# Optimization experiments

Hardware: AMD Instinct MI355X
Metric: run time of the kernel (lower is better)

## Reference

```python
import math
import jax, jax.numpy as jnp
from jax import lax
import numpy as np

D_MODEL = 2048
BATCH = 16
SEQ = 256
DEPTH = 2
DEC_BATCH = 8
DEC_SEQ = 1024
PAST_LEN = 256

GRID_W = 64
EPS = 1e-6
HY_CH = 512
HY_ORDER = 2
HY_SHORT = 3
HY_BANDS = 16
HY_EMB = 1 + 2 * HY_BANDS
HY_FF = 64
HY_FAST_DECAY = 0.3
HY_SLOW_DECAY = 1.5
HY_TARGET = 1e-2
HY_W3_STD = 0.1 * HY_FF ** -0.5
HY_IN = 3 * HY_CH
GLA_HEADS = 4
GLA_DK = 64
GLA_DV = 128
GLA_LOWRANK = 16
GLA_TAU = 16.0
GLA_CHUNK = 64
GLA_QK = GLA_HEADS * GLA_DK
GLA_VW = GLA_HEADS * GLA_DV
GLA_IN = 2 * GLA_QK + 2 * GLA_VW + 2 * GLA_LOWRANK
MLA_HEADS = 8
MLA_Q_RANK = 384
MLA_KV_RANK = 256
MLA_NOPE = 128
MLA_ROPE = 64
MLA_V = 128
MLA_IN = MLA_Q_RANK + MLA_KV_RANK + MLA_ROPE
ROPE_THETA = 10000.0
Q_BLOCK = 128
D_IN = HY_IN + GLA_IN + MLA_IN
MIX_W = HY_CH + GLA_VW + MLA_HEADS * MLA_V
D_FF = -(-8 * D_MODEL // (3 * 256)) * 256


def _split(t, sizes):
    pts = [int(p) for p in np.cumsum(sizes)[:-1]]
    return jnp.split(t, pts, axis=-1)


def rms_norm(x, g):
    xf = x.astype(jnp.float32)
    y = xf * lax.rsqrt(jnp.mean(xf * xf, axis=-1, keepdims=True) + EPS)
    return (y * g.astype(jnp.float32)).astype(x.dtype)


def short_conv(u, w, b):
    L = u.shape[1]
    p = HY_SHORT // 2
    up = jnp.pad(u, ((0, 0), (p, p), (0, 0)))
    return sum(up[:, i:i + L] * w[i] for i in range(HY_SHORT)) + b


def hyena_filters(L, w1, b1, freq, w2, b2, w3):
    t = jnp.linspace(0.0, 1.0, L, dtype=jnp.float32)[:, None]
    w = 2.0 * math.pi * jnp.arange(L, dtype=jnp.float32)[:, None] / L
    f = jnp.linspace(1e-4, HY_BANDS - 1, HY_BANDS, dtype=jnp.float32)
    z = jnp.concatenate([t, jnp.cos(f * w), -jnp.sin(f * w)], axis=-1)
    h = jnp.sin(freq[0] * (z @ w1 + b1))
    h = jnp.sin(freq[1] * (h @ w2 + b2))
    h = (h @ w3).astype(jnp.float32).reshape(L, 2, HY_ORDER, HY_CH)
    min_decay = math.log(HY_TARGET) / HY_SLOW_DECAY
    max_decay = math.log(HY_TARGET) / HY_FAST_DECAY
    delta = jnp.abs(jnp.linspace(min_decay, max_decay, HY_CH, dtype=jnp.float32))
    h = h * jnp.exp(-t[:, :, None, None] * delta)
    k_fwd, k_bwd = h[:, 0], h[:, 1]
    zero = jnp.zeros((1, HY_ORDER, HY_CH), jnp.float32)
    return jnp.concatenate([k_fwd, zero, k_bwd[1:][::-1]], axis=0)


def hyena_mixer(u, conv_w, conv_b, w1, b1, freq, w2, b2, w3, skip):
    L = u.shape[1]
    uc = short_conv(u, conv_w, conv_b).astype(jnp.float32)
    v, x1, x2 = jnp.split(uc, 3, axis=-1)
    k_f = jnp.fft.rfft(hyena_filters(L, w1, b1, freq, w2, b2, w3), n=2 * L, axis=0)
    z = v
    for o, gate in enumerate((x1, x2)):
        z_f = jnp.fft.rfft(z, n=2 * L, axis=1)
        conv = jnp.fft.irfft(z_f * k_f[:, o], n=2 * L, axis=1)[:, :L]
        z = gate * (conv + z * skip[o].astype(jnp.float32))
    return z.astype(u.dtype)


def gla_chunked(q, k, v, log_a, s0):
    B, H, L, dk = q.shape
    dv = v.shape[-1]
    n = L // GLA_CHUNK
    def chunks(t):
        return t.reshape(B, H, n, GLA_CHUNK, t.shape[-1])
    q, k, v, log_a = chunks(q), chunks(k), chunks(v), chunks(log_a)
    cum = jnp.cumsum(log_a, axis=3)
    total = cum[:, :, :, -1]
    q_dec = q * jnp.exp(cum)
    k_inv = k * jnp.exp(-cum)
    k_end = k * jnp.exp(total[:, :, :, None] - cum)
    mask = jnp.tril(jnp.ones((GLA_CHUNK, GLA_CHUNK), dtype=bool))
    att = jnp.where(mask, jnp.einsum('bhncd,bhnsd->bhncs', q_dec, k_inv), 0.0)
    o_intra = jnp.einsum('bhncs,bhnse->bhnce', att, v)
    kv_chunk = jnp.einsum('bhncd,bhnce->bhnde', k_end, v)
    def step(s, inp):
        qd, dec, kvc = inp
        o = jnp.einsum('bhcd,bhde->bhce', qd, s)
        return dec[..., None] * s + kvc, o
    xs = (jnp.moveaxis(q_dec, 2, 0), jnp.moveaxis(jnp.exp(total), 2, 0), jnp.moveaxis(kv_chunk, 2, 0))
    s_fin, o_inter = lax.scan(step, s0, xs)
    o = o_intra + jnp.moveaxis(o_inter, 0, 2)
    return o.reshape(B, H, L, dv), s_fin


def gla_mixer(u, s0f, s0b, wa_f, ba_f, wa_b, ba_b, norm_g):
    B, L, _ = u.shape
    q, k, v, g, af, ab = _split(u, (GLA_QK, GLA_QK, GLA_VW, GLA_VW, GLA_LOWRANK, GLA_LOWRANK))
    def heads(t, d):
        return t.reshape(B, L, GLA_HEADS, d).transpose(0, 2, 1, 3).astype(jnp.float32)
    q = heads(q, GLA_DK) * GLA_DK ** -0.5
    k = heads(k, GLA_DK)
    v = heads(v, GLA_DV)
    la_f = heads(jax.nn.log_sigmoid((af @ wa_f + ba_f).astype(jnp.float32)), GLA_DK) / GLA_TAU
    la_b = heads(jax.nn.log_sigmoid((ab @ wa_b + ba_b).astype(jnp.float32)), GLA_DK) / GLA_TAU
    o_f, s_f = gla_chunked(q, k, v, la_f, s0f.astype(jnp.float32))
    def flip(t):
        return t[:, :, ::-1]
    o_b, s_b = gla_chunked(flip(q), flip(k), flip(v), flip(la_b), s0b.astype(jnp.float32))
    o = rms_norm(o_f + flip(o_b), norm_g)
    o = o.transpose(0, 2, 1, 3).reshape(B, L, GLA_VW) * jax.nn.silu(g.astype(jnp.float32))
    return o.astype(u.dtype), s_f, s_b


def axial_rope(x):
    L = x.shape[1]
    rows = L // GRID_W
    row = jnp.repeat(jnp.arange(rows), GRID_W)
    col = jnp.tile(jnp.arange(GRID_W), rows)
    half = MLA_ROPE // 2
    inv = ROPE_THETA ** (-jnp.arange(0, half, 2, dtype=jnp.float32) / half)
    extra = (1,) * (x.ndim - 3)
    def rot(xa, pos):
        ang = (pos.astype(jnp.float32)[:, None] * inv).reshape((L,) + extra + (half // 2,))
        cos, sin = jnp.cos(ang), jnp.sin(ang)
        x1, x2 = jnp.split(xa.astype(jnp.float32), 2, axis=-1)
        return jnp.concatenate([x1 * cos - x2 * sin, x1 * sin + x2 * cos], axis=-1)
    return jnp.concatenate([rot(x[..., :half], row), rot(x[..., half:], col)], axis=-1).astype(x.dtype)


def mla_attend(q_nope, q_rope, k_nope, k_rope, v):
    B, Lq, H, _ = q_nope.shape
    nb = Lq // Q_BLOCK
    scale = (MLA_NOPE + MLA_ROPE) ** -0.5
    def blocks(t):
        return jnp.moveaxis(t.reshape((B, nb, Q_BLOCK) + t.shape[2:]), 1, 0)
    def one_block(qs):
        qn, qr = qs
        s = jnp.einsum('bqhd,bkhd->bhqk', qn, k_nope) + jnp.einsum('bqhd,bkd->bhqk', qr, k_rope)
        p = jax.nn.softmax(s.astype(jnp.float32) * scale, axis=-1).astype(v.dtype)
        return jnp.einsum('bhqk,bkhd->bqhd', p, v)
    out = lax.map(one_block, (blocks(q_nope), blocks(q_rope)))
    return jnp.moveaxis(out, 0, 1).reshape(B, Lq, H * MLA_V)


def mla_mixer(u, q_norm, w_uq, kv_norm, w_ukv, ctx=None):
    B, L, _ = u.shape
    cq, ckv, krope = _split(u, (MLA_Q_RANK, MLA_KV_RANK, MLA_ROPE))
    q = (rms_norm(cq, q_norm) @ w_uq).reshape(B, L, MLA_HEADS, MLA_NOPE + MLA_ROPE)
    q_nope, q_rope = q[..., :MLA_NOPE], q[..., MLA_NOPE:]
    ckv = rms_norm(ckv, kv_norm)
    if ctx is None:
        keys_ckv, keys_rope = ckv, krope
    else:
        ctx_ckv, ctx_krope = ctx
        q_rope = axial_rope(q_rope)
        keys_ckv = jnp.concatenate([ckv, ctx_ckv.astype(ckv.dtype)], axis=1)
        keys_rope = jnp.concatenate([axial_rope(krope), ctx_krope.astype(krope.dtype)], axis=1)
    Lk = keys_ckv.shape[1]
    kv = (keys_ckv @ w_ukv).reshape(B, Lk, MLA_HEADS, MLA_NOPE + MLA_V)
    k_nope, v = kv[..., :MLA_NOPE], kv[..., MLA_NOPE:]
    return mla_attend(q_nope, q_rope, k_nope, keys_rope, v), ckv, krope


def trunk_layer(x, mod, lp, ctx=None):
    B = x.shape[0]
    sh1, sc1, g1, sh2, sc2, g2 = [m[:, None] for m in jnp.split(mod, 6, axis=-1)]
    h = rms_norm(x, lp['ln_mix']) * (1.0 + sc1) + sh1
    u_hy, u_gla, u_mla = _split(h @ lp['w_in'], (HY_IN, GLA_IN, MLA_IN))
    y_hy = hyena_mixer(u_hy, lp['hy_conv_w'], lp['hy_conv_b'], lp['hy_filt_w1'], lp['hy_filt_b1'],
                       lp['hy_filt_freq'], lp['hy_filt_w2'], lp['hy_filt_b2'], lp['hy_filt_w3'], lp['hy_skip'])
    if ctx is None:
        s0 = jnp.zeros((B, GLA_HEADS, GLA_DK, GLA_DV), jnp.float32)
        s0f, s0b, mla_ctx = s0, s0, None
    else:
        ctx_ckv, ctx_krope, s0f, s0b = ctx
        mla_ctx = (ctx_ckv, ctx_krope)
    y_gla, s_f, s_b = gla_mixer(u_gla, s0f, s0b, lp['gla_wa_f'], lp['gla_ba_f'], lp['gla_wa_b'],
                                lp['gla_ba_b'], lp['gla_norm'])
    y_mla, ckv, krope = mla_mixer(u_mla, lp['mla_q_norm'], lp['mla_w_uq'], lp['mla_kv_norm'],
                                  lp['mla_w_ukv'], mla_ctx)
    y = jnp.concatenate([y_hy, y_gla.astype(y_hy.dtype), y_mla.astype(y_hy.dtype)], axis=-1) @ lp['w_out']
    x = x + g1 * y
    h = rms_norm(x, lp['ln_ffn']) * (1.0 + sc2) + sh2
    gate, up = jnp.split(h @ lp['w_ffn_in'], 2, axis=-1)
    x = x + g2 * ((jax.nn.silu(gate) * up) @ lp['w_ffn_out'])
    return x, ((ckv, krope, s_f, s_b) if ctx is None else None)


def setup_inputs(seed: int = 0) -> dict:
    key = jax.random.key(seed)
    ks = iter(jax.random.split(key, 48))
    def nrm(shape, s):
        return jax.random.normal(next(ks), shape, jnp.float32) * s
    def gain(shape):
        return 1.0 + nrm(shape, 0.02)
    return {
        'x_prompt': nrm((BATCH, SEQ, D_MODEL), 1.0),
        'x_sample': nrm((DEC_BATCH, DEC_SEQ, D_MODEL), 1.0),
        'cache_mla_ckv': nrm((DEC_BATCH, DEPTH, PAST_LEN, MLA_KV_RANK), 1.0),
        'cache_mla_krope': nrm((DEC_BATCH, DEPTH, PAST_LEN, MLA_ROPE), 1.0),
        'state_gla_fwd': nrm((DEC_BATCH, DEPTH, GLA_HEADS, GLA_DK, GLA_DV), 2.0),
        'state_gla_bwd': nrm((DEC_BATCH, DEPTH, GLA_HEADS, GLA_DK, GLA_DV), 2.0),
        'c': nrm((DEC_BATCH, D_MODEL), 1.0),
        'c_ctx': nrm((D_MODEL,), 1.0),
        'w_mod': nrm((DEPTH, D_MODEL, 6 * D_MODEL), 0.5 * D_MODEL ** -0.5),
# ... rest of the reference not shown
```

## Files before the change

### kernel.hip

```cpp
#include <hip/hip_runtime.h>
#include <hip/hip_cooperative_groups.h>
#include <cstdio>
#include <cstdint>
namespace cg = cooperative_groups;
#ifndef REP_ATTN
#define REP_ATTN 1
#endif
#ifndef REP_GLA
#define REP_GLA 1
#endif
#ifndef REP_HY
#define REP_HY 1
#endif
#ifndef REP_P0
#define REP_P0 1
#endif

#define LAS __attribute__((address_space(3)))
typedef unsigned short bf16_t;
typedef short bf16x8 __attribute__((ext_vector_type(8)));
typedef short s16x4 __attribute__((ext_vector_type(4)));
typedef float f32x4 __attribute__((ext_vector_type(4)));
typedef float f32x2 __attribute__((ext_vector_type(2)));
typedef float f32x16 __attribute__((ext_vector_type(16)));
typedef unsigned u32x4 __attribute__((ext_vector_type(4)));
typedef unsigned u32x2 __attribute__((ext_vector_type(2)));

constexpr int DM = 2048, MC = 4096, ML = 8192, MT = MC + ML;
constexpr int NMOD = 6 * DM;
constexpr int DFF = 5632;
constexpr int NT_ = 2304, NN_ = 1792;
constexpr int MKV = MT + 2048;
constexpr float EPS = 1e-6f;
constexpr int UN_Q = 0, UN_K = 256, UN_G = 512, UN_CQ = 1024, UN_CKV = 1408, UN_KR = 1664, UN_AF = 1728, UN_AB = 1744;
constexpr int UT_HY = 0, UT_GK = 1536, UT_GV = 1792;
constexpr size_t O_Y = 0, O_CKV = (size_t)MT * DM, O_KR = O_CKV + 2097152, O_GF = O_KR + 524288, O_GB = O_GF + 1048576;

constexpr size_t al(size_t x) { return (x + 255) & ~(size_t)255; }
constexpr size_t WS_MOD = 0;
constexpr size_t WS_WINT = al(WS_MOD + 2 * 9 * NMOD * 4);
constexpr size_t WS_WINN = al(WS_WINT + (size_t)2 * NT_ * DM * 2);
constexpr size_t WS_WUQ = al(WS_WINN + (size_t)2 * NN_ * DM * 2);
constexpr size_t WS_WUK = al(WS_WUQ + (size_t)2 * 1536 * 384 * 2);
constexpr size_t WS_WUV = al(WS_WUK + (size_t)2 * 1024 * 256 * 2);
constexpr size_t WS_WOUT = al(WS_WUV + (size_t)2 * 1024 * 256 * 2);
constexpr size_t WS_WF1 = al(WS_WOUT + (size_t)2 * DM * DM * 2);
constexpr size_t WS_WF2 = al(WS_WF1 + (size_t)2 * 2 * DFF * DM * 2);
constexpr size_t WS_HF = al(WS_WF2 + (size_t)2 * DM * DFF * 2);
constexpr size_t HF_L = (size_t)2 * 512 * 512 + (size_t)2 * 512 * 2048;
constexpr size_t WS_XN = al(WS_HF + 2 * HF_L * 2);
constexpr size_t WS_CKVN = al(WS_XN + (size_t)MT * DM * 2);
constexpr size_t WS_KRB = al(WS_CKVN + (size_t)2 * MKV * 256 * 2);
constexpr size_t WS_YMIX = al(WS_KRB + (size_t)2 * MKV * 64 * 2);
constexpr size_t WS_X1 = al(WS_YMIX + (size_t)MT * DM * 2);
constexpr size_t WS_X2 = al(WS_X1 + (size_t)MT * DM * 4);
constexpr size_t WS_UT = al(WS_X2 + (size_t)MT * DM * 4);
constexpr size_t WS_UN = al(WS_UT + (size_t)NT_ * MT * 2);
constexpr size_t WS_CQN = al(WS_UN + (size_t)MT * NN_ * 2);
constexpr size_t WS_Q = al(WS_CQN + (size_t)MT * 384 * 2);
constexpr size_t WS_KN = al(WS_Q + (size_t)MT * 1536 * 2);
constexpr size_t WS_VT = al(WS_KN + (size_t)MKV * 1024 * 2);
constexpr size_t WS_OF = al(WS_VT + (size_t)1024 * MKV * 2);
constexpr size_t WS_OB = al(WS_OF + (size_t)MT * 512 * 4);
constexpr size_t WS_MIXEND = al(WS_OB + (size_t)MT * 512 * 4);
constexpr size_t WS_H = WS_UT;
constexpr size_t WS_END = WS_MIXEND;
static_assert(WS_H + (size_t)MT * DFF * 2 <= WS_MIXEND, "H overlay fits");

constexpr int LDS_BYTES = 147456;

__device__ __forceinline__ float bf2f(bf16_t v) { return __uint_as_float((unsigned)v << 16); }
__device__ __forceinline__ unsigned f2bf(float f) { unsigned u = __float_as_uint(f); return (u + 0x7fffu + ((u >> 16) & 1u)) >> 16; }
__device__ __forceinline__ unsigned pk2(float lo, float hi) { return f2bf(lo) | (f2bf(hi) << 16); }
__device__ __forceinline__ float lo16(unsigned w) { return __uint_as_float(w << 16); }
__device__ __forceinline__ float hi16(unsigned w) { return __uint_as_float(w & 0xffff0000u); }
__device__ __forceinline__ float wave_sum(float v) {
#pragma unroll
    for (int o = 1; o < 64; o <<= 1) v += __shfl_xor(v, o);
    return v;
}
__device__ __forceinline__ float sin_turns(float t) { return __builtin_amdgcn_sinf(t); }
__device__ __forceinline__ float cos_turns(float t) { return __builtin_amdgcn_cosf(t); }
__device__ __forceinline__ float sin_rad(float x) { float t = x * 0.15915494309189535f; t -= floorf(t); return __builtin_amdgcn_sinf(t); }
__device__ __forceinline__ float siluf(float x) { return x / (1.f + __expf(-x)); }

namespace pg8 {
constexpr int BM = 256, BK = 64, HALF = 128, HTB = HALF * BK * 2, STAGE_BYTES = 8 * HTB, NXCD = 8, WGM = 8;
__host__ __device__ __forceinline__ int lds_byte(int r, int c) { const int st = (r >> 4) * 2 + (c >> 5), rr = r & 15, cc = c & 31, ob = rr * 64 + cc * 2; return st * 1024 + (ob ^ (((ob >> 9) & 1) << 5)); }
__host__ __device__ __forceinline__ void stage_rc(int b, int& R, int& C) { const int st = b / 1024, sb = b % 1024, swz = sb ^ (((sb >> 9) & 1) << 5); R = (st >> 1) * 16 + swz / 64; C = (st & 1) * 32 + (swz % 64) / 2; }
__host__ __device__ __forceinline__ int perm32(int rho) { const int n = rho >> 4, i = rho & 15; return 8 * (i >> 2) + 4 * n + (i & 3); }

struct Unit { int pm, pn, gi; };
struct Gemms { const bf16_t* A0; const bf16_t* B0; const bf16_t* A1; const bf16_t* B1; int K; };

struct MultiOrder {
    int nM0, nN0, nM1, nN1, n0, nwg, G, c;
    __device__ __forceinline__ void init(int G_, int c_, int M0, int N0, int M1, int N1) { G = G_; c = c_; nM0 = M0 / BM; nN0 = N0 / BM; nM1 = M1 / BM; nN1 = N1 / BM; n0 = nM0 * nN0; nwg = n0 + nM1 * nN1; }
    __device__ __forceinline__ bool next(int i, Unit& u) const {
        const long L = (long)i * G + c; if (L >= nwg) return false;
        int wgid = (int)L; { const int q = nwg / NXCD, r = nwg % NXCD, xcd = wgid % NXCD, o = wgid / NXCD; wgid = (xcd < r ? xcd * (q + 1) : r * (q + 1) + (xcd - r) * q) + o; }
        const int s = wgid >= n0 ? 1 : 0;
        const int loc = wgid - (s ? n0 : 0);
        const int nm = s ? nM1 : nM0, nn = s ? nN1 : nN0;
        const int nig = WGM * nn, gid = loc / nig, fm = gid * WGM, gsz = (nm - fm) < WGM ? (nm - fm) : WGM;
        u.pm = fm + ((loc % nig) % gsz); u.pn = (loc % nig) / gsz; u.gi = s; return true;
    }
};

__device__ __forceinline__ unsigned cvt_pk_bf16(float lo, float hi) { unsigned r; asm volatile("v_cvt_pk_bf16_f32 %0, %1, %2" : "=v"(r) : "v"(lo), "v"(hi)); return r; }

struct EpiStore {
    static constexpr bool PERM = true;
    bf16_t* O0; bf16_t* O1; int ld0, ld1;
    __device__ __forceinline__ void operator()(const f32x4 (&acc)[2][2][4][2], const Unit& u, int wr, int wc, int fr, int fq) const {
        bf16_t* base = u.gi >= 1 ? O1 : O0; const int ld = u.gi >= 1 ? ld1 : ld0;
        const int row0 = u.pm * BM + wr * 64 + fr, col0 = u.pn * BM + wc * 32 + 8 * fq;
#pragma unroll
        for (int ai = 0; ai < 2; ++ai)
#pragma unroll
            for (int m = 0; m < 4; ++m) { bf16_t* rowp = base + (size_t)(row0 + ai * HALF + m * 16) * ld + col0;
#pragma unroll
                for (int bj = 0; bj < 2; ++bj) { const f32x4 v0 = acc[ai][bj][m][0], v1 = acc[ai][bj][m][1];
                    u32x4 w; w.x = cvt_pk_bf16(v0[0], v0[1]); w.y = cvt_pk_bf16(v0[2], v0[3]); w.z = cvt_pk_bf16(v1[0], v1[1]); w.w = cvt_pk_bf16(v1[2], v1[3]);
                    *(u32x4*)(rowp + bj * HALF) = w; } }
    }
};
struct EpiSwiGLU {
    static constexpr bool PERM = true;
    bf16_t* O;
    __device__ __forceinline__ void operator()(const f32x4 (&acc)[2][2][4][2], const Unit& u, int wr, int wc, int fr, int fq) const {
        const int row0 = u.pm * BM + wr * 64 + fr, col0 = u.pn * HALF + wc * 32 + 8 * fq;
#pragma unroll
        for (int ai = 0; ai < 2; ++ai)
#pragma unroll
            for (int m = 0; m < 4; ++m) { bf16_t* rowp = O + (size_t)(row0 + ai * HALF + m * 16) * DFF + col0;
                float h[8];
#pragma unroll
                for (int n = 0; n < 2; ++n)
#pragma unroll
                    for (int e = 0; e < 4; ++e) { const float g = acc[ai][0][m][n][e], up = acc[ai][1][m][n][e]; h[n * 4 + e] = g * __builtin_amdgcn_rcpf(1.f + __expf(-g)) * up; }
                u32x4 w; w.x = cvt_pk_bf16(h[0], h[1]); w.y = cvt_pk_bf16(h[2], h[3]); w.z = cvt_pk_bf16(h[4], h[5]); w.w = cvt_pk_bf16(h[6], h[7]);
                *(u32x4*)rowp = w; }
    }
};
struct EpiResGate {
    static constexpr bool PERM = false;
    const float* base0; const float* base1; int split; float* out; const float* mod; int goff;
    __device__ __forceinline__ void operator()(const f32x4 (&acc)[2][2][4][2], const Unit& u, int wr, int wc, int fr, int fq) const {
        const int r9 = u.pm < 16 ? 8 : ((u.pm - 16) >> 2);
// ... 28 lines not shown
    const size_t kstep = (size_t)(BK * 2);
    const size_t hstep = (size_t)HALF * K * 2;
    const size_t tstep = 2 * hstep;
    const unsigned ldsw = (unsigned)wid * 1024u;
    const int aoff = lds_byte(wr * 64 + fr, fq * 8), boff = lds_byte(wc * 32 + fr, fq * 8);
#define PG8_SA(b, h) (((b) * 2 + (h)) * HTB)
#define PG8_SB(b, h) ((4 + (b) * 2 + (h)) * HTB)
#define PG8_STAGE(bufoff, gbase, voff) do { _Pragma("unroll") for (int _i = 0; _i < 2; ++_i) \
        __builtin_amdgcn_global_load_lds((const unsigned*)((const char*)(gbase) + (voff)[_i]), (LAS unsigned*)(lds + (bufoff) + ldsw + _i * 8192), 16, 0, 0); } while (0)
#define PG8_LDA(dst, b, h) do { _Pragma("unroll") for (int m = 0; m < 4; ++m) _Pragma("unroll") for (int k = 0; k < 2; ++k) dst[m][k] = *(const LAS bf16x8*)(lds + PG8_SA(b, h) + aoff + m * 2048 + k * 1024); } while (0)
#define PG8_LDB(dst, b, h) do { _Pragma("unroll") for (int n = 0; n < 2; ++n) _Pragma("unroll") for (int k = 0; k < 2; ++k) dst[n][k] = *(const LAS bf16x8*)(lds + PG8_SB(b, h) + boff + n * 2048 + k * 1024); } while (0)
#define PG8_MMA(ai, bj, At, Bt) do { __builtin_amdgcn_s_setprio(1); _Pragma("unroll") for (int m = 0; m < 4; ++m) _Pragma("unroll") for (int n = 0; n < 2; ++n) _Pragma("unroll") for (int k = 0; k < 2; ++k) \
        acc[ai][bj][m][n] = __builtin_amdgcn_mfma_f32_16x16x32_bf16(Bt[n][k], At[m][k], acc[ai][bj][m][n], 0, 0, 0); __builtin_amdgcn_s_setprio(0); } while (0)
#define PG8_WAIT_V(n) asm volatile("s_waitcnt vmcnt(" #n ")" ::: "memory")
#define PG8_WAIT_L(n) asm volatile("s_waitcnt lgkmcnt(" #n ")" ::: "memory")
#define PG8_BAR __builtin_amdgcn_s_barrier()
#define PG8_SCHED __builtin_amdgcn_sched_barrier(0)
#define PG8_ABASE(u) ((const char*)((u).gi >= 1 ? g.A1 : g.A0) + (size_t)(u).pm * tstep)
#define PG8_BBASE(u) ((const char*)((u).gi >= 1 ? g.B1 : g.B0) + (size_t)(u).pn * tstep)
    Unit cur, nxt; int ui = 0;
    if (!S.next(0, cur)) return;
    f32x4 acc[2][2][4][2];
#pragma unroll
    for (int a = 0; a < 2; ++a)
#pragma unroll
        for (int b = 0; b < 2; ++b)
#pragma unroll
            for (int m = 0; m < 4; ++m)
#pragma unroll
                for (int n = 0; n < 2; ++n) acc[a][b][m][n] = (f32x4){0.f, 0.f, 0.f, 0.f};
    bf16x8 At[4][2], B0[2][2], B1[2][2];
    const char* cA = PG8_ABASE(cur); const char* cB = PG8_BBASE(cur);
    PG8_STAGE(PG8_SB(0, 0), cB, voffB); PG8_STAGE(PG8_SB(0, 1), cB + hstep, voffB); PG8_STAGE(PG8_SA(0, 0), cA, voffA); PG8_STAGE(PG8_SA(0, 1), cA + hstep, voffA);
    if (wr == 1) PG8_BAR;
    PG8_WAIT_V(2); PG8_BAR;
    PG8_STAGE(PG8_SB(1, 0), cB + kstep, voffB); PG8_STAGE(PG8_SA(1, 0), cA + kstep, voffA); PG8_STAGE(PG8_SB(1, 1), cB + hstep + kstep, voffB);
    PG8_WAIT_V(6); PG8_BAR;
    for (;;) {
        const bool has_next = S.next(ui + 1, nxt);
        const char* nA = has_next ? PG8_ABASE(nxt) : cA; const char* nB = has_next ? PG8_BBASE(nxt) : cB;
        for (int t = 0; t < nt; t += 2) {
            const bool last = (t == nt - 2);
            const char* a1 = cA + (size_t)(t + 1) * kstep;
            const char* a2 = last ? nA : cA + (size_t)(t + 2) * kstep; const char* b2 = last ? nB : cB + (size_t)(t + 2) * kstep;
            const char* a3 = a2 + kstep; const char* b3 = b2 + kstep;
            PG8_LDB(B0, 0, 0); PG8_LDB(B1, 0, 1); PG8_SCHED; PG8_LDA(At, 0, 0); PG8_STAGE(PG8_SA(1, 1), a1 + hstep, voffA);
            PG8_WAIT_V(8); PG8_WAIT_L(0); PG8_BAR; PG8_MMA(0, 0, At, B0); PG8_MMA(0, 1, At, B1); PG8_BAR; PG8_SCHED;
            PG8_LDA(At, 0, 1); PG8_STAGE(PG8_SB(0, 0), b2, voffB); PG8_STAGE(PG8_SB(0, 1), b2 + hstep, voffB); PG8_STAGE(PG8_SA(0, 0), a2, voffA);
            PG8_WAIT_V(8); PG8_WAIT_L(0); PG8_BAR; PG8_MMA(1, 0, At, B0); PG8_MMA(1, 1, At, B1); PG8_BAR; PG8_SCHED;
            PG8_LDB(B0, 1, 0); PG8_LDB(B1, 1, 1); PG8_SCHED; PG8_LDA(At, 1, 0); PG8_STAGE(PG8_SA(0, 1), a2 + hstep, voffA);
            PG8_WAIT_V(8); PG8_WAIT_L(0); PG8_BAR; PG8_MMA(0, 0, At, B0); PG8_MMA(0, 1, At, B1); PG8_BAR; PG8_SCHED;
            PG8_LDA(At, 1, 1); PG8_STAGE(PG8_SB(1, 0), b3, voffB); PG8_STAGE(PG8_SB(1, 1), b3 + hstep, voffB); PG8_STAGE(PG8_SA(1, 0), a3, voffA);
            PG8_WAIT_V(8); PG8_WAIT_L(0); PG8_BAR; PG8_MMA(1, 0, At, B0); PG8_MMA(1, 1, At, B1); PG8_BAR; PG8_SCHED;
        }
        if (wr == 0) PG8_BAR;
        E(acc, cur, wr, wc, fr, fq);
        if (!has_next) break;
#pragma unroll
        for (int a = 0; a < 2; ++a)
#pragma unroll
            for (int b = 0; b < 2; ++b)
#pragma unroll
                for (int m = 0; m < 4; ++m)
#pragma unroll
                    for (int n = 0; n < 2; ++n) acc[a][b][m][n] = (f32x4){0.f, 0.f, 0.f, 0.f};
        cur = nxt; cA = nA; cB = nB; ++ui;
        if (wr == 1) PG8_BAR;
    }
    PG8_WAIT_V(0);
    PG8_BAR;
#undef PG8_SA
#undef PG8_SB
#undef PG8_STAGE
#undef PG8_LDA
#undef PG8_LDB
#undef PG8_MMA
#undef PG8_WAIT_V
#undef PG8_WAIT_L
#undef PG8_BAR
#undef PG8_SCHED
#undef PG8_ABASE
#undef PG8_BBASE
}
}

struct Args { const float* in[35]; float* out; unsigned char* ws; int pad0, pad1; };
enum { I_XP = 0, I_XS, I_CCKV, I_CKR, I_SGF, I_SGB, I_C, I_CCTX, I_WMOD, I_BMOD, I_LNMIX, I_WIN, I_HCW, I_HCB, I_HW1, I_HB1, I_HFREQ, I_HW2, I_HB2, I_HW3, I_HSKIP,
       I_WAF, I_BAF, I_WAB, I_BAB, I_GNORM, I_QNORM, I_WUQ, I_KVNORM, I_WUKV, I_WOUT, I_LNFFN, I_WF1, I_WF2, I_LNFIN };

struct Frame {
    LAS unsigned char* lds;
    int G, bid;
    const float* const* in; float* out; unsigned char* ws;
};
struct Ids { int tid, lane, wave; };
__device__ __forceinline__ Ids get_ids() { int t = threadIdx.x; asm volatile("" : "+v"(t)); Ids r; r.tid = t; r.lane = t & 63; r.wave = __builtin_amdgcn_readfirstlane(t >> 6); return r; }
#define WSP(T, off) ((T*)(F.ws + (off)))

__device__ __forceinline__ void transpose_item(const float* W, int ldn, int k0, int n0, bf16_t* WT, int ldk, int row0, LAS float* scr, int lane) {
    float v[32];
#pragma unroll
    for (int i = 0; i < 32; ++i) { const int kk = 2 * i + (lane >> 5); v[i] = W[(size_t)(k0 + kk) * ldn + n0 + (lane & 31)]; }
#pragma unroll
    for (int i = 0; i < 32; ++i) { const int kk = 2 * i + (lane >> 5); scr[kk * 33 + (lane & 31)] = v[i]; }
    asm volatile("s_waitcnt lgkmcnt(0)" ::: "memory");
    const int c = lane & 7;
#pragma unroll
    for (int j = 0; j < 4; ++j) { const int n = (lane >> 3) + 8 * j; const LAS float* s = scr + (8 * c) * 33 + n;
        u32x4 o; o.x = pk2(s[0 * 33], s[1 * 33]); o.y = pk2(s[2 * 33], s[3 * 33]); o.z = pk2(s[4 * 33], s[5 * 33]); o.w = pk2(s[6 * 33], s[7 * 33]);
        *(u32x4*)(WT + (size_t)(row0 + n) * ldk + k0 + 8 * c) = o; }
    asm volatile("s_waitcnt lgkmcnt(0)" ::: "memory");
}

__device__ __forceinline__ void p0_weights(Frame& F) {
    const Ids I = get_ids();
    LAS float* scr = (LAS float*)(F.lds + I.wave * 16384);
    const int gw = F.bid * 8 + I.wave, NGW = F.G * 8;
    constexpr int I_IN = 32 * 119, I_UQ = 6 * 48, I_UKV = 4 * 64, I_OUT = 32 * 64, I_F1 = 32 * 352, I_F2 = 88 * 64, I_L = I_IN + I_UQ + I_UKV + I_OUT + I_F1 + I_F2;
    for (int it = gw; it < 2 * I_L; it += NGW) {
        const int l = it / I_L; int r = it % I_L;
        if (r < I_IN) {
            const int kb = r / 119, nb = r % 119, n0 = nb * 32; const float* W = F.in[I_WIN] + (size_t)l * DM * 3808;
            bf16_t* WT = WSP(bf16_t, WS_WINT) + (size_t)l * NT_ * DM; bf16_t* WN = WSP(bf16_t, WS_WINN) + (size_t)l * NN_ * DM;
            if (n0 < 1536) transpose_item(W, 3808, kb * 64, n0, WT, DM, n0, scr, I.lane);
            else if (n0 < 1792) transpose_item(W, 3808, kb * 64, n0, WN, DM, UN_Q + (n0 - 1536), scr, I.lane);
            else if (n0 < 2048) { transpose_item(W, 3808, kb * 64, n0, WT, DM, UT_GK + (n0 - 1792), scr, I.lane); transpose_item(W, 3808, kb * 64, n0, WN, DM, UN_K + (n0 - 1792), scr, I.lane); }
            else if (n0 < 2560) transpose_item(W, 3808, kb * 64, n0, WT, DM, UT_GV + (n0 - 2048), scr, I.lane);
            else if (n0 < 3072) transpose_item(W, 3808, kb * 64, n0, WN, DM, UN_G + (n0 - 2560), scr, I.lane);
            else if (n0 < 3104) transpose_item(W, 3808, kb * 64, n0, WN, DM, UN_AF + (n0 - 3072), scr, I.lane);
            else if (n0 < 3488) transpose_item(W, 3808, kb * 64, n0, WN, DM, UN_CQ + (n0 - 3104), scr, I.lane);
            else if (n0 < 3744) transpose_item(W, 3808, kb * 64, n0, WN, DM, UN_CKV + (n0 - 3488), scr, I.lane);
            else transpose_item(W, 3808, kb * 64, n0, WN, DM, UN_KR + (n0 - 3744), scr, I.lane);
            continue; }
        r -= I_IN;
        if (r < I_UQ) { const int kb = r / 48, nb = r % 48; transpose_item(F.in[I_WUQ] + (size_t)l * 384 * 1536, 1536, kb * 64, nb * 32, WSP(bf16_t, WS_WUQ) + (size_t)l * 1536 * 384, 384, nb * 32, scr, I.lane); continue; }
        r -= I_UQ;
        if (r < I_UKV) { const int kb = r / 64, nb = r % 64, n0 = nb * 32, h = n0 >> 8, j = n0 & 255;
            if (j < 128) transpose_item(F.in[I_WUKV] + (size_t)l * 256 * 2048, 2048, kb * 64, n0, WSP(bf16_t, WS_WUK) + (size_t)l * 1024 * 256, 256, h * 128 + j, scr, I.lane);
            else transpose_item(F.in[I_WUKV] + (size_t)l * 256 * 2048, 2048, kb * 64, n0, WSP(bf16_t, WS_WUV) + (size_t)l * 1024 * 256, 256, h * 128 + (j - 128), scr, I.lane);
            continue; }
        r -= I_UKV;
        if (r < I_OUT) { const int kb = r / 64, nb = r % 64; transpose_item(F.in[I_WOUT] + (size_t)l * DM * DM, DM, kb * 64, nb * 32, WSP(bf16_t, WS_WOUT) + (size_t)l * DM * DM, DM, nb * 32, scr, I.lane); continue; }
        r -= I_OUT;
        if (r < I_F1) { const int kb = r / 352, nb = r % 352, n0 = nb * 32; const int up = n0 >= DFF, j = up ? n0 - DFF : n0;
            transpose_item(F.in[I_WF1] + (size_t)l * DM * 2 * DFF, 2 * DFF, kb * 64, n0, WSP(bf16_t, WS_WF1) + (size_t)l * 2 * DFF * DM, DM, 256 * (j >> 7) + (up ? 128 : 0) + (j & 127), scr, I.lane); continue; }
        r -= I_F1;
        { const int kb = r / 64, nb = r % 64; transpose_item(F.in[I_WF2] + (size_t)l * DFF * DM, DM, kb * 64, nb * 32, WSP(bf16_t, WS_WF2) + (size_t)l * DM * DFF, DFF, nb * 32, scr, I.lane); }
    }
    { const int gt = F.bid * 512 + I.tid, NT = F.G * 512;
      for (int i = gt; i < 2 * 8192; i += NT) { const int l = i / 8192, e = i % 8192; *(u32x4*)(WSP(bf16_t, WS_WINN) + (size_t)l * NN_ * DM + (size_t)1760 * DM + e * 8) = (u32x4){0u, 0u, 0u, 0u}; } }
    { const int gt = F.bid * 512 + I.tid, NT = F.G * 512;
      for (int i = gt; i < 2 * 2048 * 64; i += NT) { const int l = i / (2048 * 64), e = i % (2048 * 64), rr = e >> 6, c4 = (e & 63) * 4, b = rr >> 8, j = rr & 255;
          const f32x4 v = *(const f32x4*)(F.in[I_CCKV] + ((size_t)(b * 2 + l) * 256 + j) * 256 + c4);
          *(u32x2*)(WSP(bf16_t, WS_CKVN) + ((size_t)l * MKV + MT + rr) * 256 + c4) = (u32x2){pk2(v[0], v[1]), pk2(v[2], v[3])}; }
      for (int i = gt; i < 2 * 2048 * 16; i += NT) { const int l = i / (2048 * 16), e = i % (2048 * 16), rr = e >> 4, c4 = (e & 15) * 4, b = rr >> 8, j = rr & 255;
          const f32x4 v = *(const f32x4*)(F.in[I_CKR] + ((size_t)(b * 2 + l) * 256 + j) * 64 + c4);
          *(u32x2*)(WSP(bf16_t, WS_KRB) + ((size_t)l * MKV + MT + rr) * 64 + c4) = (u32x2){pk2(v[0], v[1]), pk2(v[2], v[3])}; } }
}

__device__ __forceinline__ void p0_mod(Frame& F) {
    const Ids I = get_ids();
    LAS float* sc = (LAS float*)F.lds;
    LAS float* red = (LAS float*)(F.lds + 9 * 2048 * 4);
    for (int i = I.tid; i < 9 * 2048; i += 512) { const int r = i >> 11, k = i & 2047; const float c = r < 8 ? F.in[I_C][r * 2048 + k] : F.in[I_CCTX][k]; sc[i] = siluf(c); }
    __syncthreads();
    for (int it = F.bid; it < 2 * 384; it += F.G) {
// ... 375 lines not shown
        for (int i = 0; i < 8; ++i) y[i] = o[i] * rstd * gn[dv0 + i] * siluf(gg[i]);
        *(u32x4*)(WSP(bf16_t, WS_YMIX) + (size_t)m * DM + 512 + 8 * lane) = (u32x4){pk2(y[0], y[1]), pk2(y[2], y[3]), pk2(y[4], y[5]), pk2(y[6], y[7])};
    }
}

template <int GRP> __device__ __forceinline__ void hyena_unit(Frame& F, int l, int c) {
    const Ids I = get_ids();
    constexpr int L = GRP ? 1024 : 256, NB = GRP ? 8 : 16, NTT = L / 128, ZSTR = 2 * L + 16;
    constexpr int O_HR = 0, O_RT = 2 * L * 16, O_ZA = O_RT + 4 * L, O_ZB = O_ZA + NB * ZSTR, O_G1 = O_ZB + NB * ZSTR, O_G2 = O_G1 + NB * ZSTR;
    static_assert(O_G2 + NB * ZSTR <= 131072, "hyena LDS");
    const int tid = I.tid, lane = I.lane, wave = I.wave, li = lane & 15, lg = lane >> 4;
    const bf16_t* UT = WSP(bf16_t, WS_UT);
    const float* cw = F.in[I_HCW] + (size_t)l * 3 * 1536; const float* cb = F.in[I_HCB] + (size_t)l * 1536;
    const bf16_t* RF = WSP(bf16_t, WS_HF) + (size_t)l * HF_L + (GRP ? (size_t)2 * 512 * 512 : 0);
    LAS unsigned char* lds = F.lds;
    __syncthreads();
    auto stage_rt = [&](int o) { if (tid < 2 * L / 8) *(LAS u32x4*)(lds + O_RT + tid * 16) = *(const u32x4*)(RF + ((size_t)o * 512 + c) * (2 * L) + tid * 8); };
    stage_rt(0);
#pragma unroll
    for (int a3 = 0; a3 < 3; ++a3) { const int cc = a3 * 512 + c; const float w0 = cw[cc], w1 = cw[1536 + cc], w2 = cw[3072 + cc], bs = cb[cc];
        const int dst = a3 == 0 ? O_ZA : (a3 == 1 ? O_G1 : O_G2);
        for (int p = tid; p < NB * L / 8; p += 512) { const int bb = p / (L / 8), s8 = (p % (L / 8)) * 8;
            const bf16_t* ur = UT + (size_t)cc * MT + (GRP ? MC + bb * 1024 : bb * 256) + s8;
            const u32x4 w = *(const u32x4*)ur; float u[10];
            u[0] = s8 > 0 ? bf2f(ur[-1]) : 0.f; u[9] = s8 + 8 < L ? bf2f(ur[8]) : 0.f;
            u[1] = lo16(w.x); u[2] = hi16(w.x); u[3] = lo16(w.y); u[4] = hi16(w.y); u[5] = lo16(w.z); u[6] = hi16(w.z); u[7] = lo16(w.w); u[8] = hi16(w.w);
            float y[8];
#pragma unroll
            for (int j = 0; j < 8; ++j) y[j] = w0 * u[j] + w1 * u[j + 1] + w2 * u[j + 2] + bs;
            *(LAS u32x4*)(lds + dst + bb * ZSTR + s8 * 2) = (u32x4){pk2(y[0], y[1]), pk2(y[2], y[3]), pk2(y[4], y[5]), pk2(y[6], y[7])}; } }
    __syncthreads();
    auto expand_hr = [&]() { for (int p = tid; p < 2 * L; p += 512) { const LAS bf16_t* rt = (const LAS bf16_t*)(lds + O_RT) + p;
            unsigned w[4];
#pragma unroll
            for (int k = 0; k < 4; ++k) { const unsigned a = p + 2 * k < 2 * L ? rt[2 * k] : 0, bq = p + 2 * k + 1 < 2 * L ? rt[2 * k + 1] : 0; w[k] = a | (bq << 16); }
            *(LAS u32x4*)(lds + O_HR + p * 16) = (u32x4){w[0], w[1], w[2], w[3]}; } };
    expand_hr();
    __syncthreads();
#pragma unroll 1
    for (int o = 0; o < 2; ++o) {
        const int zin = o == 0 ? O_ZA : O_ZB, gin = o == 0 ? O_G1 : O_G2;
        f32x4 acc[NTT];
#pragma unroll
        for (int i = 0; i < NTT; ++i) acc[i] = (f32x4){0.f, 0.f, 0.f, 0.f};
        const LAS unsigned char* zrow = lds + zin + (li & (NB - 1)) * ZSTR + lg * 16;
        const int rr = (-li) & 7;
#pragma unroll 2
        for (int sb = 0; sb < L / 32; ++sb) {
            const bf16x8 bfrag = *(const LAS bf16x8*)(zrow + sb * 64);
#pragma unroll
            for (int i = 0; i < NTT; ++i) { const int t0 = 16 * (wave + 8 * i); const int x0 = L - t0 + 32 * sb - li + 8 * lg;
                const bf16x8 afrag = *(const LAS bf16x8*)(lds + O_HR + x0 * 16);
                acc[i] = __builtin_amdgcn_mfma_f32_16x16x32_bf16(afrag, bfrag, acc[i], 0, 0, 0); }
        }
        (void)rr;
        const float skip = F.in[I_HSKIP][(size_t)l * 1024 + o * 512 + c];
        if (o == 0) stage_rt(1);
        if (li < NB) {
#pragma unroll
            for (int i = 0; i < NTT; ++i) { const int t = 16 * (wave + 8 * i) + 4 * lg;
                const u32x2 zw = *(const LAS u32x2*)(lds + zin + li * ZSTR + t * 2), gw = *(const LAS u32x2*)(lds + gin + li * ZSTR + t * 2);
                float y[4];
                y[0] = lo16(gw.x) * (acc[i][0] + lo16(zw.x) * skip); y[1] = hi16(gw.x) * (acc[i][1] + hi16(zw.x) * skip);
                y[2] = lo16(gw.y) * (acc[i][2] + lo16(zw.y) * skip); y[3] = hi16(gw.y) * (acc[i][3] + hi16(zw.y) * skip);
                if (o == 0) *(LAS u32x2*)(lds + O_ZB + li * ZSTR + t * 2) = (u32x2){pk2(y[0], y[1]), pk2(y[2], y[3])};
                else { bf16_t* Y = WSP(bf16_t, WS_YMIX) + (size_t)((GRP ? MC + li * 1024 : li * 256) + t) * DM + c;
#pragma unroll
                    for (int e = 0; e < 4; ++e) Y[(size_t)e * DM] = (bf16_t)f2bf(y[e]); } }
        }
        if (o == 0) { __syncthreads(); expand_hr(); __syncthreads(); }
    }
}
__device__ __forceinline__ void phase_hyena(Frame& F, int l) {
    for (int u = F.bid; u < 1024; u += F.G) { if (u < 512) hyena_unit<1>(F, l, u); else hyena_unit<0>(F, l, u - 512); }
    __syncthreads();
}

__global__ void __launch_bounds__(512, 2) fwd_kernel(Args args) {
    extern __shared__ __attribute__((aligned(16))) unsigned char lds_raw[];
    cg::grid_group grid = cg::this_grid();
    Frame F;
    F.lds = (LAS unsigned char*)lds_raw;
    F.G = gridDim.x; F.bid = blockIdx.x; F.in = args.in; F.out = args.out; F.ws = args.ws;

    for (int rep = 0; rep < REP_P0; ++rep) {
    p0_mod(F);
    p0_filters(F);
    __syncthreads();
    p0_weights(F);
    __syncthreads();
    }
    grid.sync();

    for (int l = 0; l < 2; ++l) {
        const float* xa = l == 0 ? F.in[I_XP] : WSP(float, WS_X2); const float* xb = l == 0 ? F.in[I_XS] : WSP(float, WS_X2); const int split = l == 0 ? MC : MT;
        const float* modl = WSP(float, WS_MOD) + (size_t)l * 9 * NMOD;
        phase_norm(F, l, xa, xb, split, F.in[I_LNMIX] + l * DM, 1 * DM, 0 * DM);
        grid.sync();
        { pg8::Gemms g; g.K = DM; g.A0 = WSP(bf16_t, WS_WINT) + (size_t)l * NT_ * DM; g.B0 = WSP(bf16_t, WS_XN); g.A1 = WSP(bf16_t, WS_XN); g.B1 = WSP(bf16_t, WS_WINN) + (size_t)l * NN_ * DM;
          pg8::MultiOrder S; S.init(F.G, F.bid, NT_, MT, MT, NN_);
          pg8::EpiStore E; E.O0 = WSP(bf16_t, WS_UT); E.ld0 = MT; E.O1 = WSP(bf16_t, WS_UN); E.ld1 = NN_;
          pg8::gemm_phase(F.lds, g, S, E); }
        grid.sync();
        phase_prep(F, l);
        grid.sync();
        { pg8::Gemms g; g.K = 384; g.A0 = WSP(bf16_t, WS_CQN); g.B0 = WSP(bf16_t, WS_WUQ) + (size_t)l * 1536 * 384; g.A1 = g.A0; g.B1 = g.B0;
          pg8::MultiOrder S; S.init(F.G, F.bid, MT, 1536, 0, 0);
          pg8::EpiStore E; E.O0 = E.O1 = WSP(bf16_t, WS_Q); E.ld0 = E.ld1 = 1536;
          pg8::gemm_phase(F.lds, g, S, E); }
        { pg8::Gemms g; g.K = 256; const bf16_t* ck = WSP(bf16_t, WS_CKVN) + (size_t)l * MKV * 256;
          g.A0 = ck; g.B0 = WSP(bf16_t, WS_WUK) + (size_t)l * 1024 * 256; g.A1 = WSP(bf16_t, WS_WUV) + (size_t)l * 1024 * 256; g.B1 = ck;
          pg8::MultiOrder S; S.init(F.G, F.bid, MKV, 1024, 1024, MKV);
          pg8::EpiStore E; E.O0 = WSP(bf16_t, WS_KN); E.ld0 = 1024; E.O1 = WSP(bf16_t, WS_VT); E.ld1 = MKV;
          pg8::gemm_phase(F.lds, g, S, E); }
        grid.sync();
        for (int rep = 0; rep < REP_ATTN; ++rep) phase_attn(F, l);
        for (int rep = 0; rep < REP_GLA; ++rep) phase_gla(F, l);
        for (int rep = 0; rep < REP_HY; ++rep) phase_hyena(F, l);
        grid.sync();
        phase_gla_combine(F, l);
        grid.sync();
        { pg8::Gemms g; g.K = DM; g.A0 = WSP(bf16_t, WS_YMIX); g.B0 = WSP(bf16_t, WS_WOUT) + (size_t)l * DM * DM; g.A1 = g.A0; g.B1 = g.B0;
          pg8::MultiOrder S; S.init(F.G, F.bid, MT, DM, 0, 0);
          pg8::EpiResGate E; E.base0 = xa; E.base1 = xb; E.split = split; E.out = WSP(float, WS_X1); E.mod = modl; E.goff = 2 * DM;
          pg8::gemm_phase(F.lds, g, S, E); }
        grid.sync();
        phase_norm(F, l, WSP(float, WS_X1), WSP(float, WS_X1), MT, F.in[I_LNFFN] + l * DM, 4 * DM, 3 * DM);
        grid.sync();
        { pg8::Gemms g; g.K = DM; g.A0 = WSP(bf16_t, WS_XN); g.B0 = WSP(bf16_t, WS_WF1) + (size_t)l * 2 * DFF * DM; g.A1 = g.A0; g.B1 = g.B0;
          pg8::MultiOrder S; S.init(F.G, F.bid, MT, 2 * DFF, 0, 0);
          pg8::EpiSwiGLU E; E.O = WSP(bf16_t, WS_H);
          pg8::gemm_phase(F.lds, g, S, E); }
        grid.sync();
        { pg8::Gemms g; g.K = DFF; g.A0 = WSP(bf16_t, WS_H); g.B0 = WSP(bf16_t, WS_WF2) + (size_t)l * DM * DFF; g.A1 = g.A0; g.B1 = g.B0;
          pg8::MultiOrder S; S.init(F.G, F.bid, MT, DM, 0, 0);
          pg8::EpiResGate E; E.base0 = WSP(float, WS_X1); E.base1 = E.base0; E.split = MT; E.out = WSP(float, WS_X2); E.mod = modl; E.goff = 5 * DM;
          pg8::gemm_phase(F.lds, g, S, E); }
        grid.sync();
    }
    phase_final(F, WSP(float, WS_X2), F.in[I_LNFIN]);
}

extern "C" void kernel_launch(void* const* d_in, const int* in_sizes, int n_in, void* d_out, int out_size, void* d_ws, size_t ws_size, hipStream_t stream) {
    static int grid = 0;
    if (grid == 0) {
        int dev = 0, cus = 0, per_cu = 0;
        if (n_in != 35 || ws_size < WS_END) { fprintf(stderr, "kernel_launch: unexpected n_in %d / ws %zu (need %zu)\n", n_in, ws_size, (size_t)WS_END); grid = -1; return; }
        (void)hipGetDevice(&dev);
        (void)hipDeviceGetAttribute(&cus, hipDeviceAttributeMultiprocessorCount, dev);
        (void)hipFuncSetAttribute((const void*)fwd_kernel, hipFuncAttributeMaxDynamicSharedMemorySize, LDS_BYTES);
        (void)hipOccupancyMaxActiveBlocksPerMultiprocessor(&per_cu, (const void*)fwd_kernel, 512, LDS_BYTES);
        if (per_cu < 1) { fprintf(stderr, "kernel_launch: occupancy query says %d blocks/CU\n", per_cu); per_cu = 1; }
        grid = cus;
    }
    if (grid < 0) return;
    Args a{};
    for (int i = 0; i < 35; ++i) a.in[i] = (const float*)d_in[i];
    a.out = (float*)d_out; a.ws = (unsigned char*)d_ws;
    void* kargs[] = {&a};
    hipError_t e = hipLaunchCooperativeKernel((const void*)fwd_kernel, dim3(grid), dim3(512), kargs, LDS_BYTES, stream);
    if (e != hipSuccess) fprintf(stderr, "cooperative launch failed: %s (grid %d)\n", hipGetErrorString(e), grid);
}
```

Baseline: 3.841 ms.

## Replace cooperative grid.sync with hierarchical per-XCD atomic barrier

Adds a custom two-level grid barrier: blocks first arrive on a per-XCD counter, then one representative per XCD arrives on a top-level counter, with generation counters and a timeout escape. All grid.sync calls inside the layer loop are replaced by it, with the intent of cutting the cost of the many device-wide barriers per layer. It also adds REP_* macros that repeat individual phases, as timing probes that default to a single pass. The risks are memory-ordering bugs and a timeout path that silently breaks out of the barrier, which could produce wrong results under contention.

```diff
diff --git a/kernel.hip b/kernel.hip
--- a/kernel.hip
+++ b/kernel.hip
@@ -3,6 +3,30 @@
 #include <cstdio>
 #include <cstdint>
 namespace cg = cooperative_groups;
+#ifndef REP_G1
+#define REP_G1 1
+#endif
+#ifndef REP_G2
+#define REP_G2 1
+#endif
+#ifndef REP_G3
+#define REP_G3 1
+#endif
+#ifndef REP_G4
+#define REP_G4 1
+#endif
+#ifndef REP_G5
+#define REP_G5 1
+#endif
+#ifndef REP_NORM
+#define REP_NORM 1
+#endif
+#ifndef REP_MISC
+#define REP_MISC 1
+#endif
+#ifndef REP_SYNC
+#define REP_SYNC 0
+#endif
 #ifndef REP_ATTN
 #define REP_ATTN 1
 #endif
@@ -64,7 +88,8 @@
 constexpr size_t WS_OB = al(WS_OF + (size_t)MT * 512 * 4);
 constexpr size_t WS_MIXEND = al(WS_OB + (size_t)MT * 512 * 4);
 constexpr size_t WS_H = WS_UT;
-constexpr size_t WS_END = WS_MIXEND;
+constexpr size_t WS_CTL = WS_MIXEND;
+constexpr size_t WS_END = WS_CTL + 65536;
 static_assert(WS_H + (size_t)MT * DFF * 2 <= WS_MIXEND, "H overlay fits");
 
 constexpr int LDS_BYTES = 147456;
@@ -259,6 +284,67 @@
 #undef PG8_ABASE
 #undef PG8_BBASE
 }
+}
+
+#define XB_TMO      128
+#define XB_XCNT(j)  (256  + 64 * (j))
+#define XB_XSUB(j)  (1280 + 64 * (j))
+#define XB_XGEN(j)  (2304 + 64 * (j))
+#define XB_TOP      3328
+#define XB_TOPGEN   3392
+#define XCD_BAR_WORDS 3456
+#define XB_SPIN_CAP (1u << 18)
+__device__ __forceinline__ unsigned xb_ld(unsigned* p)              { return __hip_atomic_load(p, __ATOMIC_RELAXED, __HIP_MEMORY_SCOPE_AGENT); }
+__device__ __forceinline__ unsigned xb_add(unsigned* p, unsigned v) { return __hip_atomic_fetch_add(p, v, __ATOMIC_RELAXED, __HIP_MEMORY_SCOPE_AGENT); }
+__device__ __forceinline__ unsigned xb_xcc_id() { return (unsigned)__builtin_amdgcn_s_getreg((3 << 11) | 20) & 0xFu; }
+#define XB_SPIN(cond, bar) do { unsigned _sp = 0; while (cond) { __builtin_amdgcn_s_sleep(1); \
+    if ((++_sp & 255u) == 0u) { if (xb_ld(&(bar)[XB_TMO])) break; if (_sp > XB_SPIN_CAP) { atomicAdd(&(bar)[XB_TMO], 1u); break; } } } } while (0)
+struct XcdBarrier { unsigned* bar; unsigned x; volatile LAS unsigned* st; };
+__device__ __forceinline__ XcdBarrier xcd_barrier_post(unsigned* bar, volatile LAS unsigned* st) {
+    XcdBarrier b; b.bar = bar; b.x = xb_xcc_id(); b.st = st;
+    if (threadIdx.x == 0) (void)xb_add(&bar[XB_XCNT(b.x)], 1u);
+    return b;
+}
+__device__ __forceinline__ void xcd_barrier_complete(unsigned* bar, unsigned x, unsigned& nloc, unsigned& nx) {
+    const unsigned G = gridDim.x * gridDim.y * gridDim.z;
+    unsigned sum, cnt, mine, sp = 0u;
+    for (;;) {
+        sum = 0u; cnt = 0u; mine = 0u;
+#pragma unroll
+        for (unsigned j = 0; j < 16; ++j) { const unsigned c = xb_ld(&bar[XB_XCNT(j)]); sum += c; cnt += (c > 0u) ? 1u : 0u; mine = (j == x) ? c : mine; }
+        if (sum == G) break;
+        __builtin_amdgcn_s_sleep(1);
+        if ((++sp & 255u) == 0u) { if (xb_ld(&bar[XB_TMO])) break; if (sp > XB_SPIN_CAP) { atomicAdd(&bar[XB_TMO], 1u); break; } }
+    }
+    nloc = mine > 0u ? mine : 1u; nx = cnt > 0u ? cnt : 1u;
+}
+__device__ __forceinline__ void xcd_barrier(const XcdBarrier& b) {
+    asm volatile("s_waitcnt vmcnt(0)" ::: "memory");
+    __syncthreads();
+    if (threadIdx.x == 0) {
+        unsigned* bar = b.bar;
+        __builtin_amdgcn_s_waitcnt(0);
+        unsigned nloc = b.st[0], nx = b.st[1];
+        if (nloc == 0u) { xcd_barrier_complete(bar, b.x, nloc, nx); b.st[0] = nloc; b.st[1] = nx; }
+        const unsigned old = xb_add(&bar[XB_XSUB(b.x)], 1u);
+        const unsigned gen = old / nloc;
+        if (old + 1u == (gen + 1u) * nloc) {
+            __builtin_amdgcn_fence(__ATOMIC_RELEASE, "agent");
+            asm volatile("s_waitcnt vmcnt(0)" ::: "memory");
+            const unsigned og = xb_add(&bar[XB_TOP], 1u);
+            const unsigned tg = og / nx;
+            if (og + 1u == (tg + 1u) * nx) xb_add(&bar[XB_TOPGEN], 1u);
+            else XB_SPIN(xb_ld(&bar[XB_TOPGEN]) == tg, bar);
+            __builtin_amdgcn_fence(__ATOMIC_ACQUIRE, "agent");
+            xb_add(&bar[XB_XGEN(b.x)], 1u);
+            asm volatile("s_waitcnt vmcnt(0)" ::: "memory");
+        } else {
+            XB_SPIN(xb_ld(&bar[XB_XGEN(b.x)]) == gen, bar);
+            __builtin_amdgcn_fence(__ATOMIC_ACQUIRE, "agent");
+            asm volatile("s_waitcnt vmcnt(0)" ::: "memory");
+        }
+    }
+    __syncthreads();
 }
 
 struct Args { const float* in[35]; float* out; unsigned char* ws; int pad0, pad1; };
@@ -800,6 +886,10 @@
     Frame F;
     F.lds = (LAS unsigned char*)lds_raw;
     F.G = gridDim.x; F.bid = blockIdx.x; F.in = args.in; F.out = args.out; F.ws = args.ws;
+    volatile LAS unsigned* bst = (volatile LAS unsigned*)(F.lds + LDS_BYTES - 16);
+    if (threadIdx.x < 4) bst[threadIdx.x] = 0u;
+    if (blockIdx.x == 0) for (int i = threadIdx.x; i < XCD_BAR_WORDS; i += 512) WSP(unsigned, WS_CTL)[i] = 0u;
+    __syncthreads();
 
     for (int rep = 0; rep < REP_P0; ++rep) {
     p0_mod(F);
@@ -809,52 +899,55 @@
     __syncthreads();
     }
     grid.sync();
+    const XcdBarrier xbar = xcd_barrier_post(WSP(unsigned, WS_CTL), bst);
+#define GSYNC() xcd_barrier(xbar)
 
     for (int l = 0; l < 2; ++l) {
         const float* xa = l == 0 ? F.in[I_XP] : WSP(float, WS_X2); const float* xb = l == 0 ? F.in[I_XS] : WSP(float, WS_X2); const int split = l == 0 ? MC : MT;
         const float* modl = WSP(float, WS_MOD) + (size_t)l * 9 * NMOD;
-        phase_norm(F, l, xa, xb, split, F.in[I_LNMIX] + l * DM, 1 * DM, 0 * DM);
-        grid.sync();
+        for (int rep = 0; rep < REP_NORM; ++rep) phase_norm(F, l, xa, xb, split, F.in[I_LNMIX] + l * DM, 1 * DM, 0 * DM);
+        for (int rep = 0; rep < REP_SYNC; ++rep) GSYNC();
+        GSYNC();
         { pg8::Gemms g; g.K = DM; g.A0 = WSP(bf16_t, WS_WINT) + (size_t)l * NT_ * DM; g.B0 = WSP(bf16_t, WS_XN); g.A1 = WSP(bf16_t, WS_XN); g.B1 = WSP(bf16_t, WS_WINN) + (size_t)l * NN_ * DM;
           pg8::MultiOrder S; S.init(F.G, F.bid, NT_, MT, MT, NN_);
           pg8::EpiStore E; E.O0 = WSP(bf16_t, WS_UT); E.ld0 = MT; E.O1 = WSP(bf16_t, WS_UN); E.ld1 = NN_;
-          pg8::gemm_phase(F.lds, g, S, E); }
-        grid.sync();
-        phase_prep(F, l);
-        grid.sync();
+          for (int rep = 0; rep < REP_G1; ++rep) pg8::gemm_phase(F.lds, g, S, E); }
+        GSYNC();
+        for (int rep = 0; rep < REP_MISC; ++rep) phase_prep(F, l);
+        GSYNC();
         { pg8::Gemms g; g.K = 384; g.A0 = WSP(bf16_t, WS_CQN); g.B0 = WSP(bf16_t, WS_WUQ) + (size_t)l * 1536 * 384; g.A1 = g.A0; g.B1 = g.B0;
           pg8::MultiOrder S; S.init(F.G, F.bid, MT, 1536, 0, 0);
           pg8::EpiStore E; E.O0 = E.O1 = WSP(bf16_t, WS_Q); E.ld0 = E.ld1 = 1536;
-          pg8::gemm_phase(F.lds, g, S, E); }
+          for (int rep = 0; rep < REP_G2; ++rep) pg8::gemm_phase(F.lds, g, S, E); }
         { pg8::Gemms g; g.K = 256; const bf16_t* ck = WSP(bf16_t, WS_CKVN) + (size_t)l * MKV * 256;
           g.A0 = ck; g.B0 = WSP(bf16_t, WS_WUK) + (size_t)l * 1024 * 256; g.A1 = WSP(bf16_t, WS_WUV) + (size_t)l * 1024 * 256; g.B1 = ck;
           pg8::MultiOrder S; S.init(F.G, F.bid, MKV, 1024, 1024, MKV);
           pg8::EpiStore E; E.O0 = WSP(bf16_t, WS_KN); E.ld0 = 1024; E.O1 = WSP(bf16_t, WS_VT); E.ld1 = MKV;
-          pg8::gemm_phase(F.lds, g, S, E); }
-        grid.sync();
+          for (int rep = 0; rep < REP_G2; ++rep) pg8::gemm_phase(F.lds, g, S, E); }
+        GSYNC();
         for (int rep = 0; rep < REP_ATTN; ++rep) phase_attn(F, l);
         for (int rep = 0; rep < REP_GLA; ++rep) phase_gla(F, l);
         for (int rep = 0; rep < REP_HY; ++rep) phase_hyena(F, l);
-        grid.sync();
-        phase_gla_combine(F, l);
-        grid.sync();
+        GSYNC();
+        for (int rep = 0; rep < REP_MISC; ++rep) phase_gla_combine(F, l);
+        GSYNC();
         { pg8::Gemms g; g.K = DM; g.A0 = WSP(bf16_t, WS_YMIX); g.B0 = WSP(bf16_t, WS_WOUT) + (size_t)l * DM * DM; g.A1 = g.A0; g.B1 = g.B0;
           pg8::MultiOrder S; S.init(F.G, F.bid, MT, DM, 0, 0);
           pg8::EpiResGate E; E.base0 = xa; E.base1 = xb; E.split = split; E.out = WSP(float, WS_X1); E.mod = modl; E.goff = 2 * DM;
-          pg8::gemm_phase(F.lds, g, S, E); }
-        grid.sync();
-        phase_norm(F, l, WSP(float, WS_X1), WSP(float, WS_X1), MT, F.in[I_LNFFN] + l * DM, 4 * DM, 3 * DM);
-        grid.sync();
+          for (int rep = 0; rep < REP_G3; ++rep) pg8::gemm_phase(F.lds, g, S, E); }
+        GSYNC();
+        for (int rep = 0; rep < REP_NORM; ++rep) phase_norm(F, l, WSP(float, WS_X1), WSP(float, WS_X1), MT, F.in[I_LNFFN] + l * DM, 4 * DM, 3 * DM);
+        GSYNC();
         { pg8::Gemms g; g.K = DM; g.A0 = WSP(bf16_t, WS_XN); g.B0 = WSP(bf16_t, WS_WF1) + (size_t)l * 2 * DFF * DM; g.A1 = g.A0; g.B1 = g.B0;
           pg8::MultiOrder S; S.init(F.G, F.bid, MT, 2 * DFF, 0, 0);
           pg8::EpiSwiGLU E; E.O = WSP(bf16_t, WS_H);
-          pg8::gemm_phase(F.lds, g, S, E); }
-        grid.sync();
+          for (int rep = 0; rep < REP_G4; ++rep) pg8::gemm_phase(F.lds, g, S, E); }
+        GSYNC();
         { pg8::Gemms g; g.K = DFF; g.A0 = WSP(bf16_t, WS_H); g.B0 = WSP(bf16_t, WS_WF2) + (size_t)l * DM * DFF; g.A1 = g.A0; g.B1 = g.B0;
           pg8::MultiOrder S; S.init(F.G, F.bid, MT, DM, 0, 0);
           pg8::EpiResGate E; E.base0 = WSP(float, WS_X1); E.base1 = E.base0; E.split = MT; E.out = WSP(float, WS_X2); E.mod = modl; E.goff = 5 * DM;
-          pg8::gemm_phase(F.lds, g, S, E); }
-        grid.sync();
+          for (int rep = 0; rep < REP_G5; ++rep) pg8::gemm_phase(F.lds, g, S, E); }
+        GSYNC();
     }
     phase_final(F, WSP(float, WS_X2), F.in[I_LNFIN]);
 }
```

Result: faster. 3.415 ms (-11.1%).
